# Performance work log

Measured on AMD Instinct MI355X. Metric: run time of the kernel, lower is better.

Reference implementation:

```python
import math
import jax
import jax.numpy as jnp
from jax import lax
import numpy as np

D_MODEL = 1024
BATCH = 4
SEQ = 4096
DEPTH = 4

GRID_W = 64
CTX_LEN = 256
EPS = 1e-6
N_BRANCH = 3
BRANCH_W = D_MODEL // 2
N_MOD = 9
D_FF = ((8 * D_MODEL // 3 + 255) // 256) * 256
CONV_W = 4
CONV_LEFT = 2
ML_HEADS = 4
ML_DV = BRANCH_W // ML_HEADS
ML_DK = ML_DV // 2
ML_QK = ML_HEADS * ML_DK
ML_V = BRANCH_W
ML_CHUNK = 64
LRU_WIDTH = BRANCH_W
LRU_BLOCKS = 8
LRU_BLOCK = LRU_WIDTH // LRU_BLOCKS
LRU_C = 8.0
DN_HEADS = 4
DN_DV = BRANCH_W // DN_HEADS
DN_DK = DN_DV
DN_K = DN_HEADS * DN_DK
DN_V = BRANCH_W
DN_CHUNK = 64
IN_WIDTHS = (ML_QK, ML_QK, ML_V, ML_V, 4 * ML_HEADS,
             LRU_WIDTH, LRU_WIDTH,
             DN_K, DN_K, DN_V, DN_V, 4 * DN_HEADS,
             N_BRANCH * D_MODEL)
D_IN = sum(IN_WIDTHS)


def rmsnorm(x, g):
    x32 = x.astype(jnp.float32)
    y = x32 * lax.rsqrt(jnp.mean(x32 * x32, axis=-1, keepdims=True) + EPS)
    return (y * g.astype(jnp.float32)).astype(x.dtype)


def l2norm(x):
    x32 = x.astype(jnp.float32)
    return (x32 * lax.rsqrt(jnp.sum(x32 * x32, axis=-1, keepdims=True) + EPS)).astype(x.dtype)


def modulate(x, g, shift, scale):
    return rmsnorm(x, g) * (1 + scale) + shift


def centred_conv(x, w):
    L = x.shape[1]
    xp = jnp.pad(x, ((0, 0), (CONV_LEFT, CONV_W - 1 - CONV_LEFT), (0, 0)))
    return sum(xp[:, j:j + L] * w[j] for j in range(CONV_W))


def to_chunks(a, T):
    B, L = a.shape[:2]
    return jnp.moveaxis(a.reshape((B, L // T, T) + a.shape[2:]), 1, 0)


def from_chunks(a):
    nc, B, T = a.shape[:3]
    return jnp.moveaxis(a, 0, 1).reshape((B, nc * T) + a.shape[3:])


def to_colmajor(a):
    B, S = a.shape[:2]
    rows = S // GRID_W
    a = a.reshape((B, rows, GRID_W) + a.shape[2:])
    return jnp.swapaxes(a, 1, 2).reshape((B, S) + a.shape[3:])


def from_colmajor(a):
    B, S = a.shape[:2]
    rows = S // GRID_W
    a = a.reshape((B, GRID_W, rows) + a.shape[2:])
    return jnp.swapaxes(a, 1, 2).reshape((B, S) + a.shape[3:])


def bidir_prefix(scan_fn, ctx_f, ctx_b, lat_f, lat_b, init):
    flip = lambda t: tuple(jnp.flip(a, axis=1) for a in t)
    st_f, yc_f = scan_fn(ctx_f, init)
    _, yl_f = scan_fn(lat_f, st_f)
    st_b, yc_b = scan_fn(flip(ctx_b), init)
    _, yl_b = scan_fn(flip(lat_b), st_b)
    return yc_f + jnp.flip(yc_b, axis=1), yl_f + jnp.flip(yl_b, axis=1)


def mlstm_scan(inp, state):
    dtype = inp[0].dtype
    q, k, v, ig, fg = (a.astype(jnp.float32) for a in inp)
    T = ML_CHUNK
    causal = jnp.tril(jnp.ones((T, T), dtype=bool))

    def step(carry, blk):
        C, n, m = carry
        qc, kc, vc, ic, fc = blk
        b = jnp.cumsum(jax.nn.log_sigmoid(fc), axis=1)
        logD = b[:, :, None, :] - b[:, None, :, :] + ic[:, None, :, :]
        logD = jnp.where(causal[None, :, :, None], logD, -jnp.inf)
        inter = b + m[:, None, :]
        m_t = jnp.maximum(inter, jnp.max(logD, axis=2))
        w_in = jnp.exp(inter - m_t)
        s = jnp.einsum('bthd,bshd->btsh', qc, kc) * jnp.exp(logD - m_t[:, :, None, :])
        num = jnp.einsum('btsh,bshv->bthv', s, vc) + w_in[..., None] * jnp.einsum('bthd,bhdv->bthv', qc, C)
        den = jnp.sum(s, axis=2) + w_in * jnp.einsum('bthd,bhd->bth', qc, n)
        h = num / jnp.maximum(jnp.abs(den), jnp.exp(-m_t))[..., None]
        bT = b[:, -1]
        log_ws = bT[:, None, :] - b + ic
        m_new = jnp.maximum(bT + m, jnp.max(log_ws, axis=1))
        ws = jnp.exp(log_ws - m_new[:, None, :])
        dec = jnp.exp(bT + m - m_new)
        C = dec[..., None, None] * C + jnp.einsum('bth,bthd,bthv->bhdv', ws, kc, vc)
        n = dec[..., None] * n + jnp.einsum('bth,bthd->bhd', ws, kc)
        return (C, n, m_new), h

    state, h = lax.scan(step, state, tuple(to_chunks(a, T) for a in (q, k, v, ig, fg)))
    return state, from_chunks(h).astype(dtype)


def _mlstm_prep(q, k, v, gt, gate_b):
    B, L, _ = q.shape
    q = q.reshape(B, L, ML_HEADS, ML_DK) * (ML_DK ** -0.5)
    k = k.reshape(B, L, ML_HEADS, ML_DK)
    v = v.reshape(B, L, ML_HEADS, ML_DV)
    gt = gt.reshape(B, L, 4, ML_HEADS) + gate_b
    return (q, k, v, gt[:, :, 0], gt[:, :, 2]), (q, k, v, gt[:, :, 1], gt[:, :, 3])


def _mlstm_out(h, o, norm_g):
    B, L = h.shape[:2]
    h = rmsnorm(h, norm_g.reshape(ML_HEADS, ML_DV)).reshape(B, L, ML_V)
    return h * jax.nn.sigmoid(o)


def mlstm_branch(pc, pl, gate_b, norm_g, with_ctx_out):
    fc, bc = _mlstm_prep(pc[0], pc[1], pc[2], pc[4], gate_b)
    fl, bl = _mlstm_prep(pl[0], pl[1], pl[2], pl[4], gate_b)
    B = pl[0].shape[0]
    init = (jnp.zeros((B, ML_HEADS, ML_DK, ML_DV), jnp.float32),
            jnp.zeros((B, ML_HEADS, ML_DK), jnp.float32),
            jnp.zeros((B, ML_HEADS), jnp.float32))
    hc, hl = bidir_prefix(mlstm_scan, fc, bc, fl, bl, init)
    yc = _mlstm_out(hc, pc[3], norm_g) if with_ctx_out else None
    return yc, _mlstm_out(hl, pl[3], norm_g)


def blockdiag(x, w):
    B, L, C = x.shape
    return jnp.einsum('blni,nij->blnj', x.reshape(B, L, LRU_BLOCKS, LRU_BLOCK), w).reshape(B, L, C)


def lru_scan(inp, h0):
    dtype = inp[1].dtype
    log_a, bx = (a.astype(jnp.float32) for a in inp)
    a = jnp.exp(log_a)
    bx = bx.at[:, 0].add(a[:, 0] * h0)
    comb = lambda l, r: (l[0] * r[0], r[0] * l[1] + r[1])
    _, h = lax.associative_scan(comb, (a, bx), axis=1)
    return h[:, -1], h.astype(dtype)


def _lru_prep(xb, conv_w, conv_b, w_a, b_a, w_x, b_x, lam):
    xc = centred_conv(xb, conv_w) + conv_b

    def direction(d):
        r = jax.nn.sigmoid(blockdiag(xc, w_a[d]) + b_a[d])
        i = jax.nn.sigmoid(blockdiag(xc, w_x[d]) + b_x[d])
        log_a = -LRU_C * jax.nn.softplus(-lam[d]) * r
        return (log_a, jnp.sqrt(-jnp.expm1(2 * log_a)) * (i * xc))

    return direction(0), direction(1)


def lru_branch(pc, pl, conv_w, conv_b, w_a, b_a, w_x, b_x, lam, with_ctx_out):
    fc, bc = _lru_prep(pc[0], conv_w, conv_b, w_a, b_a, w_x, b_x, lam)
    fl, bl = _lru_prep(pl[0], conv_w, conv_b, w_a, b_a, w_x, b_x, lam)
    init = jnp.zeros((pl[0].shape[0], LRU_WIDTH), jnp.float32)
    hc, hl = bidir_prefix(lru_scan, fc, bc, fl, bl, init)
    yc = hc * jax.nn.gelu(pc[1]) if with_ctx_out else None
    return yc, hl * jax.nn.gelu(pl[1])


def gdn_scan(inp, S0):
    dtype = inp[0].dtype
    q, k, v, g, beta = (a.astype(jnp.float32) for a in inp)
    T = DN_CHUNK
    incl = jnp.tril(jnp.ones((T, T), dtype=bool))
    strict = jnp.tril(jnp.ones((T, T), dtype=bool), -1)
    eye = jnp.eye(T, dtype=jnp.float32)

    def step(S, blk):
        qc, kc, vc, gc, bc = blk
        qc, kc, vc = (jnp.swapaxes(a, 1, 2) for a in (qc, kc, vc))
        gc, bc = jnp.swapaxes(gc, 1, 2), jnp.swapaxes(bc, 1, 2)
        G = jnp.cumsum(gc, axis=-1)
        diff = G[..., :, None] - G[..., None, :]
        gam = jnp.where(incl, jnp.exp(jnp.where(incl, diff, 0.0)), 0.0)
        A = jnp.where(strict, bc[..., :, None] * jnp.einsum('bhtd,bhsd->bhts', kc, kc) * gam, 0.0)
        rhs = jnp.concatenate([bc[..., None] * vc, bc[..., None] * kc * jnp.exp(G)[..., None]], axis=-1)
        sol = lax.linalg.triangular_solve(eye + A, rhs, left_side=True, lower=True, unit_diagonal=True)
        u, w = sol[..., :DN_DV], sol[..., DN_DV:]
        vnew = u - jnp.einsum('bhtk,bhkv->bhtv', w, S)
        o = (jnp.exp(G)[..., None] * jnp.einsum('bhtk,bhkv->bhtv', qc, S)
             + jnp.einsum('bhts,bhsv->bhtv', jnp.einsum('bhtk,bhsk->bhts', qc, kc) * gam, vnew))
        GT = G[..., -1]
        S = (jnp.exp(GT)[..., None, None] * S
             + jnp.einsum('bhs,bhsk,bhsv->bhkv', jnp.exp(GT[..., None] - G), kc, vnew))
        return S, jnp.swapaxes(o, 1, 2)

    S, o = lax.scan(step, S0, tuple(to_chunks(a, T) for a in (q, k, v, g, beta)))
    return S, from_chunks(o).astype(dtype)


def _gdn_prep(q, k, v, ba, conv_w, a_log, dt_bias):
    B, L, _ = q.shape
    qkv = jax.nn.silu(centred_conv(jnp.concatenate([q, k, v], axis=-1), conv_w))
    q, k, v = jnp.split(qkv, [DN_K, 2 * DN_K], axis=-1)
    q = l2norm(q.reshape(B, L, DN_HEADS, DN_DK)) * (DN_DK ** -0.5)
    k = l2norm(k.reshape(B, L, DN_HEADS, DN_DK))
    v = v.reshape(B, L, DN_HEADS, DN_DV)
    ba = ba.reshape(B, L, 4, DN_HEADS).astype(jnp.float32)
    beta = jax.nn.sigmoid(ba[:, :, 0:2])
    g = -jnp.exp(a_log.astype(jnp.float32)) * jax.nn.softplus(ba[:, :, 2:4] + dt_bias.astype(jnp.float32))
    return (q, k, v, g[:, :, 0], beta[:, :, 0]), (q, k, v, g[:, :, 1], beta[:, :, 1])


def _gdn_out(o, z, norm_g):
    B, L = o.shape[:2]
    z = z.reshape(B, L, DN_HEADS, DN_DV)
    return (rmsnorm(o, norm_g) * jax.nn.silu(z)).reshape(B, L, DN_V)


def dn_branch(pc, pl, conv_w, a_log, dt_bias, norm_g, with_ctx_out):
    fc, bc = _gdn_prep(pc[0], pc[1], pc[2], pc[4], conv_w, a_log, dt_bias)
    fl, bl = _gdn_prep(to_colmajor(pl[0]), to_colmajor(pl[1]), to_colmajor(pl[2]), to_colmajor(pl[4]),
# ... rest of the reference not shown
```

## Files before the change

### kernel.hip

```cpp
#include <hip/hip_runtime.h>
#include <hip/hip_cooperative_groups.h>
#include <cstdio>
namespace cg = cooperative_groups;

#define LAS __attribute__((address_space(3)))
#define DEVI __device__ __forceinline__
typedef unsigned short bf16_t;
typedef short bf16x8 __attribute__((ext_vector_type(8)));
typedef float f32x4 __attribute__((ext_vector_type(4)));
typedef float f32x2 __attribute__((ext_vector_type(2)));
typedef unsigned u32x4 __attribute__((ext_vector_type(4)));
typedef unsigned u32x2 __attribute__((ext_vector_type(2)));

constexpr int D = 1024, NBATCH = 4, SEQ = 4096, CTXL = 256, DEPTH = 4, DFF = 2816, DINP = 7936;
constexpr int MLAT = NBATCH * SEQ, MTOT = MLAT + NBATCH * CTXL;
constexpr int NCH = 68;
constexpr int C_MLQ = 0, C_MLK = 256, C_MLV = 512, C_MLO = 1024, C_MLG = 1536, C_LRX = 1552, C_LRY = 2064,
              C_DNQ = 2576, C_DNZ = 4112, C_DNBA = 4624, C_GATE = 4640, C_END = 7712;
constexpr float EPS = 1e-6f;

constexpr size_t SZ_WGU = (size_t)2 * DFF * D * 2, SZ_WDN = (size_t)D * DFF * 2;
constexpr size_t WS_MOD = 16384;
constexpr size_t WS_WGU = 1u << 20;
constexpr size_t WS_WDN = WS_WGU + 2 * SZ_WGU;
constexpr size_t WS_WIN = WS_WDN + 2 * SZ_WDN;
constexpr size_t WS_WBR = WS_WIN + (size_t)DINP * D * 2;
constexpr size_t WS_WOUT = WS_WBR + (size_t)3 * D * 512 * 2;
constexpr size_t WS_WLRU = WS_WOUT + (size_t)D * D * 2;
constexpr size_t WS_X = WS_WLRU + (size_t)32 * 64 * 64 * 2;
constexpr size_t WS_H = WS_X + (size_t)MTOT * D * 4;
constexpr size_t WS_Y = WS_H + (size_t)MTOT * D * 2;
constexpr size_t WS_P = WS_Y + (size_t)MTOT * D * 4;
constexpr size_t WS_GU = WS_P + (size_t)MTOT * DINP * 2;
constexpr size_t WS_GB = WS_GU + (size_t)2176 * 64 * 128 * 2;
constexpr size_t WS_GN = WS_GB + (size_t)2176 * 128 * 128 * 2;
constexpr size_t WS_SM = WS_GN + (size_t)2176 * 128 * 128 * 2;
constexpr size_t SM_GDEC = 0, SM_MN = 16384, SM_MSC = SM_MN + 2176 * 64 * 4, SM_MM = SM_MSC + 2176 * 8, SM_LAGG = SM_MM + 2176 * 4 + 1024;
constexpr size_t WS_YC = WS_SM + SM_LAGG + (size_t)2 * 4 * NCH * 512 * 2 * 4 + 4096;
constexpr size_t WS_GATES = WS_YC;
constexpr size_t WS_END = WS_GATES + (size_t)2 * 2176 * 320 * 4 + 4096;
constexpr int LDS_BYTES = 155648;
constexpr int REP_GU = 1, REP_DN = 1, REP_DNC = 1, REP_GEMM = 1, DRY_ROW = 0, REP_PREP = 1, REP_PREPSEQ = 1, REP_CVT = 1, REP_GDNP = 1, REP_MLP = 1, REP_LRU0 = 1;

struct Params { const float* in[25]; float* out; unsigned char* ws; };
struct PW { unsigned char* ws; };

#define CAS __attribute__((address_space(4)))
DEVI const float* pin(int i) { const CAS char* k = (const CAS char*)__builtin_amdgcn_kernarg_segment_ptr(); return *(const float* const volatile CAS*)(k + 8 * i); }
DEVI int opaque(int v) { asm volatile("" : "+v"(v)); return v; }
DEVI unsigned char* opq(unsigned char* p) { unsigned v = (unsigned)(size_t)(LAS unsigned char*)p; asm volatile("" : "+s"(v)); return (unsigned char*)(LAS unsigned char*)(size_t)v; }
DEVI LAS unsigned char* opql(LAS unsigned char* p) { unsigned v = (unsigned)(size_t)p; asm volatile("" : "+s"(v)); return (LAS unsigned char*)(size_t)v; }
DEVI unsigned char* opq64(unsigned char* p) { unsigned long long v = (unsigned long long)p; asm volatile("" : "+s"(v)); return (unsigned char*)v; }
#define MYTID opaque(wv * 64 + (int)__builtin_amdgcn_mbcnt_hi(~0u, __builtin_amdgcn_mbcnt_lo(~0u, 0u)))
DEVI float bf2f(bf16_t v) { return __uint_as_float(((unsigned)v) << 16); }
DEVI unsigned f2bf(float f) { unsigned u = __float_as_uint(f); return (u + 0x7fffu + ((u >> 16) & 1u)) >> 16; }
DEVI unsigned pk2(float lo, float hi) { return f2bf(lo) | (f2bf(hi) << 16); }
DEVI float sigm(float x) { return __builtin_amdgcn_rcpf(1.f + __expf(-x)); }
DEVI float silu(float x) { return x * sigm(x); }
DEVI float softplus(float x) { return x > 20.f ? x : log1pf(__expf(x)); }
DEVI float logsig(float x) { return fminf(x, 0.f) - log1pf(__expf(-fabsf(x))); }
DEVI float gelu_t(float x) { float u = 0.7978845608f * (x + 0.044715f * x * x * x); float e = __expf(2.f * u); return x * (1.f - __builtin_amdgcn_rcpf(e + 1.f)); }
DEVI float wsum(float v) { for (int o = 32; o > 0; o >>= 1) v += __shfl_xor(v, o, 64); return v; }
DEVI float wmax(float v) { for (int o = 32; o > 0; o >>= 1) v = fmaxf(v, __shfl_xor(v, o, 64)); return v; }
DEVI void unpack8(u32x4 r, float* f) {
    f[0] = __uint_as_float(r[0] << 16); f[1] = __uint_as_float(r[0] & 0xffff0000u); f[2] = __uint_as_float(r[1] << 16); f[3] = __uint_as_float(r[1] & 0xffff0000u);
// ... 199 lines not shown
    DEVI void operator()(const f32x4 (&acc)[2][2][4][2], const Unit& u, int wr, int wc, int fr, int fq) const {
        const int row0 = u.pm * BM + wr * 64 + fr;
#pragma unroll
        for (int bj = 0; bj < 2; ++bj) {
            const int c0 = u.pn * BM + bj * HALF + wc * 32 + 8 * fq;
            int kind = 0;
            if (c0 >= C_MLO && c0 < C_MLG) kind = 1; else if (c0 >= C_LRY && c0 < C_DNQ) kind = 2; else if (c0 >= C_DNZ && c0 < C_DNBA) kind = 3; else if (c0 >= C_GATE) kind = 1;
#define INPROJ_STORE(FN) _Pragma("unroll") for (int ai = 0; ai < 2; ++ai) _Pragma("unroll") for (int m = 0; m < 4; ++m) { float v[8]; \
                _Pragma("unroll") for (int n = 0; n < 2; ++n) _Pragma("unroll") for (int i = 0; i < 4; ++i) { const float x = acc[ai][bj][m][n][i]; v[n * 4 + i] = FN; } \
                *(u32x4*)(O + (size_t)(row0 + ai * HALF + m * 16) * ldc + c0) = pack8(v); }
            if (kind == 0) { INPROJ_STORE(x) } else if (kind == 1) { INPROJ_STORE(sigm(x)) } else if (kind == 2) { INPROJ_STORE(gelu_t(x)) } else { INPROJ_STORE(silu(x)) }
#undef INPROJ_STORE
        }
    }
};
struct EpiBranch {
    static constexpr bool PERM = false;
    const bf16_t* P; float* T; bf16_t* U;
    DEVI void operator()(const f32x4 (&acc)[2][2][4][2], const Unit& u, int wr, int wc, int fr, int fq) const {
        const int row0 = u.pm * BM + wr * 64 + fr, col0 = u.pn * BM + wc * 32 + 4 * fq; const int z = u.z;
#pragma unroll
        for (int ai = 0; ai < 2; ++ai)
#pragma unroll
            for (int m = 0; m < 4; ++m) { const size_t row = (size_t)(row0 + ai * HALF + m * 16);
#pragma unroll
                for (int bj = 0; bj < 2; ++bj)
#pragma unroll
                    for (int n = 0; n < 2; ++n) { const int col = col0 + bj * HALF + n * 16;
                        const u32x2 gr = *(const u32x2*)(P + row * DINP + C_GATE + z * D + col);
                        f32x4 a = acc[ai][bj][m][n];
                        a[0] *= __uint_as_float(gr[0] << 16); a[1] *= __uint_as_float(gr[0] & 0xffff0000u); a[2] *= __uint_as_float(gr[1] << 16); a[3] *= __uint_as_float(gr[1] & 0xffff0000u);
                        float* tp = T + row * D + col;
                        if (z == 0) *(f32x4*)tp = a;
                        else if (z == 1) { f32x4 o = *(f32x4*)tp; *(f32x4*)tp = o + a; }
                        else { f32x4 o = *(f32x4*)tp; o = o + a; u32x2 w; w[0] = pk2(o[0], o[1]); w[1] = pk2(o[2], o[3]); *(u32x2*)(U + row * D + col) = w; }
                    } }
    }
};
}

DEVI int tok_row(bool gdn, int dir, int b, int c, int t) {
    if (c < 4) { int p = c * 64 + t; if (dir) p = 255 - p; return MLAT + b * 256 + p; }
    int p = (c - 4) * 64 + t; if (dir) p = 4095 - p;
    const int s = gdn ? ((p & 63) * 64 + (p >> 6)) : p;
    return b * 4096 + s;
}
DEVI int pos_row(bool gdn, int b, bool isctx, int p) {
    if (isctx) { if (p < 0 || p >= 256) return -1; return MLAT + b * 256 + p; }
    if (p < 0 || p >= 4096) return -1;
    const int s = gdn ? ((p & 63) * 64 + (p >> 6)) : p;
    return b * 4096 + s;
}
DEVI int dir_chunk(int dir, int j) { return dir ? (j < 4 ? 3 - j : 71 - j) : j; }

DEVI int gu_rowmap(int s) {
    const int n = s >= DFF ? 1 : 0, a = s - n * DFF, pn = a >> 7, r = a & 127, wc = r >> 5, fq = (r >> 3) & 3, bj = (r >> 2) & 1, i = r & 3;
    return 256 * pn + 128 * bj + 32 * wc + 16 * n + 4 * fq + i;
}
DEVI void cvt_tile(const float* src, int ldsrc, int Nvalid, int k0, int n0, bf16_t* dst, int lddst, int mode, float* buf, int lane) {
// ... 66 lines not shown
        for (int r = 0; r < 32; ++r) {
            const f32x4 w = *(const f32x4*)(wp + (size_t)r * 9216);
#pragma unroll
            for (int v = 0; v < 5; ++v) { const float s = sC[v * 1024 + is * 32 + r];
#pragma unroll
                for (int e = 0; e < 4; ++e) acc[v][e] += s * w[e]; }
        }
#pragma unroll
        for (int v = 0; v < 5; ++v)
#pragma unroll
            for (int e = 0; e < 4; ++e) red[tid * 20 + v * 4 + e] = acc[v][e];
        __syncthreads();
        if (tid < 320) { const int v = tid >> 6, c = tid & 63; float s = 0.f;
            for (int k = 0; k < 32; ++k) s += red[(k * 16 + (c >> 2)) * 20 + v * 4 + (c & 3)];
            MOD[((size_t)(l * 5 + v)) * 9216 + col0 + c] = s + pin(5)[(size_t)l * 9216 + col0 + c]; }
        __syncthreads();
    }
}

DEVI void rowwise_phase(const PW& pw0, int mode, int nrows, int l, int kgate, float coef, int gpost_i, int ln, int gpre_i, int kshift, int nzc, int gwave, int nwaves, int lane, int dry = 0) {
    const PW p{opq64(pw0.ws)};
    float* X = (float*)(p.ws + WS_X); float* Xw = dry ? (float*)(p.ws + WS_GN) : X; const float* Y0 = (const float*)(p.ws + WS_Y); const float* YC = (const float*)(p.ws + WS_GB); bf16_t* H = dry ? (bf16_t*)(p.ws + WS_GU) : (bf16_t*)(p.ws + WS_H);
    const float* MOD = (const float*)(p.ws + WS_MOD);
    for (int row = gwave; row < nrows; row += nwaves) {
        const int v = row < MLAT ? (row >> 12) : 4;
        f32x4 x[4];
        if (mode == 0) {
            const float* src = row < MLAT ? pin(0) + (size_t)row * D : pin(2) + (size_t)(row - MLAT) * D;
#pragma unroll
            for (int i = 0; i < 4; ++i) x[i] = *(const f32x4*)(src + lane * 4 + 256 * i);
        } else {
            f32x4 y[4]; float ss = 0.f;
            const float* Y = YC + (size_t)(row - MLAT) * D; const bf16_t* Yl = (const bf16_t*)Y0 + (size_t)row * D;
            if (row >= MLAT) {
#pragma unroll
                for (int ih = 0; ih < 2; ++ih) {
                    f32x4 t[11][2];
#pragma unroll
                    for (int z = 0; z < 11; ++z)
#pragma unroll
                        for (int i2 = 0; i2 < 2; ++i2) t[z][i2] = z < nzc ? *(const f32x4*)(Y + (size_t)z * 1024 * D + lane * 4 + 256 * (ih * 2 + i2)) : (f32x4){0.f, 0.f, 0.f, 0.f};
#pragma unroll
                    for (int i2 = 0; i2 < 2; ++i2) { f32x4 a = t[0][i2];
#pragma unroll
                        for (int z = 1; z < 11; ++z) a = a + t[z][i2];
                        y[ih * 2 + i2] = a; }
                }
            }
#pragma unroll
            for (int i = 0; i < 4; ++i) { if (row < MLAT) { const u32x2 r2 = *(const u32x2*)(Yl + lane * 4 + 256 * i); y[i] = (f32x4){__uint_as_float(r2[0] << 16), __uint_as_float(r2[0] & 0xffff0000u), __uint_as_float(r2[1] << 16), __uint_as_float(r2[1] & 0xffff0000u)}; } x[i] = *(const f32x4*)(X + (size_t)row * D + lane * 4 + 256 * i); }
#pragma unroll
            for (int i = 0; i < 4; ++i) ss += y[i][0] * y[i][0] + y[i][1] * y[i][1] + y[i][2] * y[i][2] + y[i][3] * y[i][3];
            ss = wsum(ss); const float rs = rsqrtf(ss * (1.f / D) + EPS) * coef;
            const float* gp = pin(6) + ((size_t)l * 6 + gpost_i) * D; const float* gt = MOD + ((size_t)(l * 5 + v) * 9 + kgate) * D;
#pragma unroll
            for (int i = 0; i < 4; ++i) { const f32x4 g = *(const f32x4*)(gp + lane * 4 + 256 * i), m = *(const f32x4*)(gt + lane * 4 + 256 * i);
                x[i] = x[i] + m * (y[i] * rs * g); }
        }
        if (mode == 2) {
#pragma unroll
            for (int i = 0; i < 4; ++i) *(f32x4*)((float*)pin(25) + (size_t)row * D + lane * 4 + 256 * i) = x[i];
            continue;
        }
#pragma unroll
        for (int i = 0; i < 4; ++i) *(f32x4*)(Xw + (size_t)row * D + lane * 4 + 256 * i) = x[i];
        float ss = 0.f;
#pragma unroll
        for (int i = 0; i < 4; ++i) ss += x[i][0] * x[i][0] + x[i][1] * x[i][1] + x[i][2] * x[i][2] + x[i][3] * x[i][3];
        ss = wsum(ss); const float rs = rsqrtf(ss * (1.f / D) + EPS);
        const float* gp = pin(6) + ((size_t)ln * 6 + gpre_i) * D; const float* sh = MOD + ((size_t)(ln * 5 + v) * 9 + kshift) * D; const float* sc = sh + D;
#pragma unroll
        for (int i = 0; i < 4; ++i) { const f32x4 g = *(const f32x4*)(gp + lane * 4 + 256 * i), a = *(const f32x4*)(sh + lane * 4 + 256 * i), s = *(const f32x4*)(sc + lane * 4 + 256 * i);
            const f32x4 h = x[i] * rs * g * (s + 1.f) + a; u32x2 w; w[0] = pk2(h[0], h[1]); w[1] = pk2(h[2], h[3]);
            *(u32x2*)(H + (size_t)row * D + lane * 4 + 256 * i) = w; }
    }
}

DEVI void gdn_load(const bf16_t* P, const float* convw, int b, int c, int h, int dir, int want, bf16_t* sQ, bf16_t* sK, bf16_t* sKT, bf16_t* sVT, int tid) {
    const bool isctx = c < 4;
#pragma unroll
    for (int r = 0; r < 6; ++r) {
        const int task = tid + 512 * r, seg = r >> 1, rem = task & 1023, t = rem >> 4, cgp = rem & 15;
        if (seg == 0 && !(want & 1)) continue;
        if (seg == 1 && !(want & 6)) continue;
        if (seg == 2 && !(want & 8)) continue;
        int p = (isctx ? c : c - 4) * 64 + t; if (dir) p = (isctx ? 255 : 4095) - p;
        const int ch = seg * 512 + h * 128 + cgp * 8;
        float a[8];
#pragma unroll
        for (int e = 0; e < 8; ++e) a[e] = 0.f;
#pragma unroll
        for (int j = 0; j < 4; ++j) {
            const int row = pos_row(true, b, isctx, p + j - 2);
            if (row >= 0) {
                const u32x4 raw = *(const u32x4*)(P + (size_t)row * DINP + C_DNQ + ch); float x[8]; unpack8(raw, x);
                const f32x4 w0 = *(const f32x4*)(convw + j * 1536 + ch), w1 = *(const f32x4*)(convw + j * 1536 + ch + 4);
                a[0] += w0[0] * x[0]; a[1] += w0[1] * x[1]; a[2] += w0[2] * x[2]; a[3] += w0[3] * x[3];
// ... 190 lines not shown
            const int c = c0 + u;
            bf16x8 a[4]; const u32x2 ncur = nn[u]; const float dcur = dn[u];
#pragma unroll
            for (int kk = 0; kk < 4; ++kk) a[kk] = an[u][kk];
            u32x2 sw; sw[0] = pk2(acc[0], acc[1]); sw[1] = pk2(acc[2], acc[3]);
            bf16_t* sb = sS + (c & 1) * (16 * 136);
            *(u32x2*)(sb + fr * 136 + wid * 16 + fq * 4) = sw;
            *(u32x2*)(GN + (size_t)c * 16384 + noff) = sw;
            if (c + PF < NCH) {
#pragma unroll
                for (int kk = 0; kk < 4; ++kk) an[u][kk] = *(const bf16x8*)(GB + (size_t)(c + PF) * 16384 + aoff + kk * 32);
                nn[u] = *(const u32x2*)(GN + (size_t)(c + PF) * 16384 + noff); dn[u] = GDEC[c + PF];
            }
            lbar();
            acc[0] = dcur * acc[0] + __uint_as_float(ncur[0] << 16); acc[1] = dcur * acc[1] + __uint_as_float(ncur[0] & 0xffff0000u);
            acc[2] = dcur * acc[2] + __uint_as_float(ncur[1] << 16); acc[3] = dcur * acc[3] + __uint_as_float(ncur[1] & 0xffff0000u);
#pragma unroll
            for (int kk = 0; kk < 4; ++kk) acc = MFMA16(a[kk], ldfrag(sb, 136, 0, kk * 32, lane), acc);
        }
    }
    lbar();
}

DEVI void gdn_out_item(const PW& pw0, int l, int item, unsigned char* shm_in, int wv) {
    const PW p{opq64(pw0.ws)};
    unsigned char* shm = opq(shm_in);
    const int tid = MYTID, wid = __builtin_amdgcn_readfirstlane(tid >> 6), lane = tid & 63, fr = lane & 15, fq = lane >> 4;
    const int j = item % NCH, h = (item / NCH) & 3, b = item / (NCH * 4);
    bf16_t* P = (bf16_t*)(p.ws + WS_P);
    bf16_t* sQ = (bf16_t*)shm;
    bf16_t* sK = (bf16_t*)(shm + 17408);
    bf16_t* sST = (bf16_t*)(shm + 34816);
    bf16_t* sW = (bf16_t*)(shm + 69632);
    bf16_t* sVN = (bf16_t*)(shm + 87040);
    bf16_t* sA2 = (bf16_t*)(shm + 105472);
    float* sO = (float*)(shm + 114688);
    float* sc = (float*)(shm + 148480);
#pragma unroll 1
    for (int dir = 0; dir < 2; ++dir) {
        const int c = dir_chunk(dir, j);
        const int it2 = ((dir * 4 + b) * 4 + h) * NCH + c;
        if (tid < 257) sc[tid] = ((const float*)(p.ws + WS_GATES))[(size_t)it2 * 320 + tid];
        gdn_load(P, pin(19) + (size_t)l * 4 * 1536, b, c, h, dir, 1 | 2, sQ, sK, nullptr, nullptr, tid);
        const bf16_t* GS = (const bf16_t*)(p.ws + WS_GN) + (size_t)it2 * 16384;
        const bf16_t* GW = (const bf16_t*)(p.ws + WS_H) + (size_t)it2 * 8192;
        const bf16_t* GU = (const bf16_t*)(p.ws + WS_GU) + (size_t)it2 * 8192;
#pragma unroll
// ... 38 lines not shown
                for (int kk = 0; kk < 2; ++kk) a = MFMA16(ldfrag(sA2, 72, mt * 16, kk * 32, lane), ldfrag(sVN, 72, nt * 16, kk * 32, lane), a);
                const int e = nt * 16 + fr;
#pragma unroll
                for (int jj = 0; jj < 4; ++jj) { const int t = mt * 16 + fq * 4 + jj; const int i = dir ? 63 - t : t; if (dir) sO[i * 132 + e] += a[jj]; else sO[i * 132 + e] = a[jj]; }
            }
        }
        lbar();
    }
    {
        const int i = tid >> 3, e0 = (tid & 7) * 16;
        float v[16], ss = 0.f;
#pragma unroll
        for (int e = 0; e < 16; ++e) { v[e] = sO[i * 132 + e0 + e]; ss += v[e] * v[e]; }
        ss += __shfl_xor(ss, 1, 64); ss += __shfl_xor(ss, 2, 64); ss += __shfl_xor(ss, 4, 64);
        const float rs = rsqrtf(ss * (1.f / 128.f) + EPS);
        const int row = tok_row(true, 0, b, j, i);
        bf16_t* zp = P + (size_t)row * DINP + C_DNZ + h * 128 + e0;
        const float* g = pin(22) + l * 128 + e0;
#pragma unroll
        for (int half = 0; half < 2; ++half) {
            float z[8]; unpack8(*(const u32x4*)(zp + half * 8), z); float o[8];
#pragma unroll
            for (int e = 0; e < 8; ++e) o[e] = v[half * 8 + e] * rs * g[half * 8 + e] * z[e];
            *(u32x4*)(zp + half * 8) = pack8(o);
        }
    }
    lbar();
}

DEVI float ml_gates(const PW& p, const bf16_t* P, int l, int b, int c, int h, int dir, float* sc, int lane) {
    const int row = tok_row(false, dir, b, c, lane);
    const float ig = bf2f(P[(size_t)row * DINP + C_MLG + dir * 4 + h]) + pin(10)[l * 16 + dir * 4 + h];
    const float fg = bf2f(P[(size_t)row * DINP + C_MLG + (2 + dir) * 4 + h]) + pin(10)[l * 16 + (2 + dir) * 4 + h];
    float bb = logsig(fg);
#pragma unroll
    for (int o = 1; o < 64; o <<= 1) { const float t = __shfl_up(bb, o, 64); if (lane >= o) bb += t; }
    sc[lane] = bb; sc[64 + lane] = ig;
    return __shfl(bb, 63, 64);
}
DEVI void ml_prep_item(const PW& pw0, int l, int item, unsigned char* shm_in, int wv) {
    const PW p{opq64(pw0.ws)};
    unsigned char* shm = opq(shm_in);
    const int tid = MYTID, wid = __builtin_amdgcn_readfirstlane(tid >> 6), lane = tid & 63, fr = lane & 15, fq = lane >> 4;
    const int c = item % NCH, h = (item / NCH) & 3, b = (item / (NCH * 4)) & 3, dir = item / (NCH * 16);
    const bf16_t* P = (const bf16_t*)(p.ws + WS_P);
    bf16_t* sKT = (bf16_t*)shm;
    bf16_t* sVT = (bf16_t*)(shm + 9216);
// ... 35 lines not shown
    const float* MSC = (const float*)(p.ws + WS_SM + SM_MSC);
    float* MM = (float*)(p.ws + WS_SM + SM_MM);
    for (int g = gtid; g < 32 * 4096 + 32 * 32; g += nthreads) {
        const bool isn = g >= 32 * 4096; const int gg = isn ? g - 32 * 4096 : g;
        const int chain = isn ? gg >> 5 : gg >> 12, e2 = isn ? gg & 31 : gg & 4095;
        float* base = isn ? (float*)(p.ws + WS_SM + SM_MN) + (size_t)chain * NCH * 64 + e2 * 2 : (float*)(p.ws + WS_Y) + (size_t)chain * NCH * 8192 + e2 * 2;
        const int stride = isn ? 64 : 8192;
        float m = 0.f; f32x2 C = (f32x2){0.f, 0.f};
        for (int c0 = 0; c0 < NCH; c0 += 17) {
            f32x2 kv[17]; f32x2 sc[17];
#pragma unroll
            for (int u = 0; u < 17; ++u) { kv[u] = *(const f32x2*)(base + (size_t)(c0 + u) * stride); sc[u] = *(const f32x2*)(MSC + (chain * NCH + c0 + u) * 2); }
#pragma unroll
            for (int u = 0; u < 17; ++u) {
                *(f32x2*)(base + (size_t)(c0 + u) * stride) = C;
                if (!isn && e2 == 0) MM[chain * NCH + c0 + u] = m;
                const float mn = fmaxf(sc[u][0] + m, sc[u][1]);
                const float a = __expf(sc[u][0] + m - mn), s = __expf(sc[u][1] - mn);
                C = C * a + kv[u] * s; m = mn;
            }
        }
    }
}
DEVI void ml_out_item(const PW& pw0, int l, int item, unsigned char* shm_in, int wv) {
    const PW p{opq64(pw0.ws)};
    unsigned char* shm = opq(shm_in);
    const int tid = MYTID, wid = __builtin_amdgcn_readfirstlane(tid >> 6), lane = tid & 63, fr = lane & 15, fq = lane >> 4;
    const int j = item % NCH, h = (item / NCH) & 3, b = item / (NCH * 4);
    bf16_t* P = (bf16_t*)(p.ws + WS_P);
    bf16_t* sQ = (bf16_t*)shm;
    bf16_t* sK = (bf16_t*)(shm + 9216);
    bf16_t* sVT = (bf16_t*)(shm + 18432);
    bf16_t* sCT = (bf16_t*)(shm + 36864);
    bf16_t* sS = (bf16_t*)(shm + 55296);
    float* sO = (float*)(shm + 64512);
    float* sc = (float*)(shm + 98304);
#pragma unroll 1
    for (int dir = 0; dir < 2; ++dir) {
        const int c = dir_chunk(dir, j);
        const int it2 = ((dir * 4 + b) * 4 + h) * NCH + c;
        if (wid == 0) {
            const float* gp = (const float*)(p.ws + WS_GATES) + (size_t)(2176 + it2) * 320;
            const float m = ((const float*)(p.ws + WS_SM + SM_MM))[it2];
            const float bb = gp[lane], pm = gp[192 + lane];
            sc[lane] = bb; sc[64 + lane] = gp[64 + lane];
            const float mt = bb + fmaxf(m, pm);
            sc[128 + lane] = mt; sc[192 + lane] = __expf(bb + m - mt);
// ... 54 lines not shown
                const int e = nt * 16 + fr;
#pragma unroll
                for (int jj = 0; jj < 4; ++jj) { const int t = mt * 16 + fq * 4 + jj; const int i = dir ? 63 - t : t; const float hv = a[jj] * sc[256 + t];
                    if (dir) sO[i * 132 + e] += hv; else sO[i * 132 + e] = hv; }
            }
        }
        lbar();
    }
    {
        const int i = tid >> 3, e0 = (tid & 7) * 16;
        float v[16], ss = 0.f;
#pragma unroll
        for (int e = 0; e < 16; ++e) { v[e] = sO[i * 132 + e0 + e]; ss += v[e] * v[e]; }
        ss += __shfl_xor(ss, 1, 64); ss += __shfl_xor(ss, 2, 64); ss += __shfl_xor(ss, 4, 64);
        const float rs = rsqrtf(ss * (1.f / 128.f) + EPS);
        const int row = tok_row(false, 0, b, j, i);
        bf16_t* op = P + (size_t)row * DINP + C_MLO + h * 128 + e0;
        const float* g = pin(11) + l * 512 + h * 128 + e0;
#pragma unroll
        for (int half = 0; half < 2; ++half) {
            float z[8]; unpack8(*(const u32x4*)(op + half * 8), z); float o[8];
#pragma unroll
            for (int e = 0; e < 8; ++e) o[e] = v[half * 8 + e] * rs * g[half * 8 + e] * z[e];
            *(u32x4*)(op + half * 8) = pack8(o);
        }
    }
    lbar();
}

DEVI void lru_item(const PW& pw0, int l, int item, int mode, unsigned char* shm_in, int wv) {
    const PW p{opq64(pw0.ws)};
    unsigned char* shm = opq(shm_in);
    const int tid = MYTID, wid = __builtin_amdgcn_readfirstlane(tid >> 6), lane = tid & 63, fr = lane & 15, fq = lane >> 4;
    const int n4 = item & 3, j = (item >> 2) % NCH, b = (item >> 2) / NCH; const bool isctx = j < 4;
    bf16_t* P = (bf16_t*)(p.ws + WS_P);
    bf16_t* sX = (bf16_t*)shm;
    const int p0 = (isctx ? j : j - 4) * 64;
    const float* cw = pin(12) + (size_t)l * 4 * 512; const float* cb = pin(13) + (size_t)l * 512;
    {
        const int ch = lane * 8, i0 = wid * 8;
        f32x4 w[4][2];
#pragma unroll
        for (int jj = 0; jj < 4; ++jj) { w[jj][0] = *(const f32x4*)(cw + jj * 512 + ch); w[jj][1] = *(const f32x4*)(cw + jj * 512 + ch + 4); }
        const f32x4 b0 = *(const f32x4*)(cb + ch), b1 = *(const f32x4*)(cb + ch + 4);
        u32x4 raw[11];
#pragma unroll
        for (int r = 0; r < 11; ++r) { const int row = pos_row(false, b, isctx, p0 + i0 + r - 2);
            raw[r] = (u32x4){0u, 0u, 0u, 0u}; if (row >= 0) raw[r] = *(const u32x4*)(P + (size_t)row * DINP + C_LRX + ch); }
#pragma unroll
        for (int i = 0; i < 8; ++i) {
            float a[8] = {b0[0], b0[1], b0[2], b0[3], b1[0], b1[1], b1[2], b1[3]};
#pragma unroll
            for (int jj = 0; jj < 4; ++jj) { float x[8]; unpack8(raw[i + jj], x);
// ... 50 lines not shown
                float Pq[4], Hq[4];
#pragma unroll
                for (int q = 0; q < 4; ++q) { Pq[q] = __shfl(Pl, fr + 16 * q, 64); Hq[q] = __shfl(Hl, fr + 16 * q, 64); }
                if (mode == 0) {
#pragma unroll
                    for (int qi = 0; qi < 4; ++qi) { const int q = dir ? 3 - qi : qi; Hc = Pq[q] * Hc + Hq[q]; Pc = Pq[q] * Pc; }
                } else {
                    float hh = hin;
                    float hme = hin;
#pragma unroll
                    for (int qi = 0; qi < 4; ++qi) { const int q = dir ? 3 - qi : qi; if (q == fq) hme = hh; hh = Pq[q] * hh + Hq[q]; }
                    hin = hh;
#pragma unroll
                    for (int ji = 0; ji < 4; ++ji) { const int jj = dir ? 3 - ji : ji; hme = av[mt][jj] * hme + bv[mt][jj]; hsum[mt][jj] += hme; }
                }
            }
            if (mode == 0 && fq == 0) { LAGG[aidx * 2] = Pc; LAGG[aidx * 2 + 1] = Hc; }
        }
        if (mode == 1) {
#pragma unroll
            for (int mt = 0; mt < 4; ++mt)
#pragma unroll
                for (int jj = 0; jj < 4; ++jj) { const int i = mt * 16 + fq * 4 + jj; const int row = pos_row(false, b, isctx, p0 + i);
                    bf16_t* yp = P + (size_t)row * DINP + C_LRY + ch; *yp = (bf16_t)f2bf(hsum[mt][jj] * bf2f(*yp)); }
        }
    }
    lbar();
}
DEVI void lru_seq(const PW& pw0, int gtid, int nthreads) {
    const PW p{opq64(pw0.ws)};
    float* LAGG = (float*)(p.ws + WS_SM + SM_LAGG);
    for (int g = gtid; g < 4096; g += nthreads) {
        const int ch = g & 511, db = g >> 9;
        float h = 0.f;
        for (int c0 = 0; c0 < NCH; c0 += 17) {
            f32x2 v[17];
#pragma unroll
            for (int u = 0; u < 17; ++u) v[u] = *(const f32x2*)(LAGG + (((size_t)db * NCH + c0 + u) * 512 + ch) * 2);
#pragma unroll
            for (int u = 0; u < 17; ++u) { LAGG[(((size_t)db * NCH + c0 + u) * 512 + ch) * 2] = h; h = v[u][0] * h + v[u][1]; }
        }
    }
}

DEVI void gate_phase(const PW& pw0, int l, int gwave, int nwaves, int lane) {
    const PW p{opq64(pw0.ws)};
    const bf16_t* P = (const bf16_t*)(p.ws + WS_P);
// ... 95 lines not shown
    mod_phase(pw, shm, wv);
    { TIDS convert_phase(pw, 0, shm, gwave, nwaves, wid, lane); }
    }
    grid.sync();
    { TIDS rowwise_phase(pw, 0, MTOT, 0, 0, 0.f, 0, 0, 0, 0, 0, gwave, nwaves, lane); }
    gsync(bar, xst, G, wv);

#pragma unroll 1
    for (int l = 0; l < DEPTH; ++l) {
        const bool last = l == DEPTH - 1;
#pragma unroll 1
        for (int f = 0; f < 2; ++f) {
            if (f == 1) {
                { WSQ pg8::Gemm g{Hb, (const bf16_t*)(ws + WS_WIN), 68, 31, D, D, 1, 0, 0, 0, 0, D, 0}; pg8::Order S; S.init(68, 31, 1, G, blockIdx.x);
                  pg8::EpiInProj E{Pb, DINP}; for (int rep = 0; rep < REP_GEMM; ++rep) pg8::gemm_phase(lds, g, S, E, wv); }
                gsync(bar, xst, G, wv);
                { TIDS gate_phase(pw, l, gwave, nwaves, lane); }
                gsync(bar, xst, G, wv);
#pragma unroll 1
                for (int rep2 = 0; rep2 < REP_PREPSEQ; ++rep2) {
#pragma unroll 1
                for (int rep = 0; rep < REP_PREP; ++rep)
                {
                    for (int it = blockIdx.x; it < 2176; it += G) gdn_prep_item(pw, l, it, shm, wv);
                    for (int it = (blockIdx.x + G / 2) % G; it < 2176; it += G) ml_prep_item(pw, l, it, shm, wv);
                    for (int it = (blockIdx.x + G / 4) % G; it < 1088; it += G) lru_item(pw, l, it, 0, shm, wv);
                }
                gsync(bar, xst, G, wv);
                for (int u = blockIdx.x; u < 256; u += G) gdn_seq_unit(pw, u, shm, wv);
                { TIDS ml_seq(pw, gtid, nthreads); }
                { TIDS lru_seq(pw, gtid, nthreads); }
                gsync(bar, xst, G, wv);
                }
                for (int it = blockIdx.x; it < 1088; it += G) { if (last && (it % NCH) < 4) continue; gdn_out_item(pw, l, it, shm, wv); }
                for (int it = (blockIdx.x + G / 4) % G; it < 1088; it += G) { if (last && (it % NCH) < 4) continue; ml_out_item(pw, l, it, shm, wv); }
                for (int it = (blockIdx.x + G / 2) % G; it < 1088; it += G) { if (last && ((it >> 2) % NCH) < 4) continue; lru_item(pw, l, it, 1, shm, wv); }
                gsync(bar, xst, G, wv);
                const int nM = last ? 64 : 68;
                { WSQ pg8::Gemm g{Pb, (const bf16_t*)(ws + WS_WBR), nM, 4, 512, DINP, 3, C_MLO, C_LRY, C_DNZ, D * 512, 512, 0}; pg8::Order S; S.init(nM, 4, 3, G, blockIdx.x);
                  pg8::EpiBranch E{Pb, Yb, Hb}; for (int rep = 0; rep < REP_GEMM; ++rep) pg8::gemm_phase(lds, g, S, E, wv); }
                gsync(bar, xst, G, wv);
                { WSQ pg8::Gemm g{Hb, (const bf16_t*)(ws + WS_WOUT), 64, 4, D, D, 1, 0, 0, 0, 0, D, 0}; pg8::Order S; S.init(64, 4, 1, G, blockIdx.x);
                  pg8::EpiBf16Y E{(bf16_t*)Yb, D}; for (int rep = 0; rep < REP_GEMM; ++rep) pg8::gemm_phase(lds, g, S, E, wv); }
                if (!last) { WSQ pg8::Gemm g{Hb, (const bf16_t*)(ws + WS_WOUT), 4, 4, 256, D, 4, 0, 0, 0, 256, D, 256}; pg8::Order S; S.init(4, 4, 4, G, blockIdx.x, 64, 1);
                  pg8::EpiF32 E{(float*)(ws + WS_GB), D, MLAT, (size_t)1024 * D}; pg8::gemm_phase(lds, g, S, E, wv); }
                gsync(bar, xst, G, wv);
                { TIDS if (DRY_ROW) { rowwise_phase(pw, 1, nM * 256, l, 5, 1.f, 3, l, 4, 6, 4, gwave, nwaves, lane, 1); } rowwise_phase(pw, 1, nM * 256, l, 5, 1.f, 3, l, 4, 6, 4, gwave, nwaves, lane); }
                gsync(bar, xst, G, wv);
            }
            const int nM = (last && f == 1) ? 64 : 68;
            { WSQ pg8::Gemm g{Hb, (const bf16_t*)(ws + WS_WGU + f * SZ_WGU), nM, 22, D, D, 1, 0, 0, 0, 0, D, 0}; pg8::Order S; S.init(nM, 22, 1, G, blockIdx.x);
              pg8::EpiSwiGLU E{Pb, DFF}; for (int rep = 0; rep < REP_GU; ++rep) pg8::gemm_phase(lds, g, S, E, wv); }
            gsync(bar, xst, G, wv);
            { WSQ pg8::Gemm g{Pb, (const bf16_t*)(ws + WS_WDN + f * SZ_WDN), 64, 4, DFF, DFF, 1, 0, 0, 0, 0, DFF, 0}; pg8::Order S; S.init(64, 4, 1, G, blockIdx.x);
              pg8::EpiBf16Y E{(bf16_t*)Yb, D}; for (int rep = 0; rep < REP_DN; ++rep) pg8::gemm_phase(lds, g, S, E, wv); }
            if (nM == 68) { WSQ pg8::Gemm g{Pb, (const bf16_t*)(ws + WS_WDN + f * SZ_WDN), 4, 4, 256, DFF, 11, 0, 0, 0, 256, DFF, 256}; pg8::Order S; S.init(4, 4, 11, G, blockIdx.x, 64, 1);
              pg8::EpiF32 E{(float*)(ws + WS_GB), D, MLAT, (size_t)1024 * D}; for (int rep = 0; rep < REP_DNC; ++rep) pg8::gemm_phase(lds, g, S, E, wv); }
            gsync(bar, xst, G, wv);
            if (f == 0) { TIDS if (DRY_ROW) { rowwise_phase(pw, 1, nM * 256, l, 2, 0.5f, 1, l, 2, 3, 11, gwave, nwaves, lane, 1); } rowwise_phase(pw, 1, nM * 256, l, 2, 0.5f, 1, l, 2, 3, 11, gwave, nwaves, lane); }
            else if (!last) { { TIDS if (DRY_ROW) { rowwise_phase(pw, 1, nM * 256, l, 8, 0.5f, 5, l + 1, 0, 0, 11, gwave, nwaves, lane, 1); } rowwise_phase(pw, 1, nM * 256, l, 8, 0.5f, 5, l + 1, 0, 0, 11, gwave, nwaves, lane); } for (int rep = 0; rep < REP_CVT; ++rep) { TIDS convert_phase(pw, l + 1, shm, gwave, nwaves, wid, lane); } }
            else { TIDS rowwise_phase(pw, 2, MLAT, l, 8, 0.5f, 5, 0, 0, 0, 0, gwave, nwaves, lane); }
            gsync(bar, xst, G, wv);
        }
// ... 24 lines not shown
```

Baseline: 9.131 ms.

## Batch epilogue loads and prefetch next row in rowwise phase

The branch GEMM epilogue now issues all gate and accumulator loads for half a tile before doing any math or stores, so memory latency overlaps. The rowwise phase software-pipelines the next row's Y and X loads and hoists the parameter loads ahead of the reduction. The LRU output path splits its read-multiply and its write into two separate loops. The change also adds disabled dry-run and repeat knobs for profiling, and the extra prefetch registers may raise register pressure.

Measured after the change: 8.650 ms. -5.3%, faster.

```diff
diff --git a/kernel.hip b/kernel.hip
--- a/kernel.hip
+++ b/kernel.hip
@@ -40,7 +40,7 @@
 constexpr size_t WS_GATES = WS_YC;
 constexpr size_t WS_END = WS_GATES + (size_t)2 * 2176 * 320 * 4 + 4096;
 constexpr int LDS_BYTES = 155648;
-constexpr int REP_GU = 1, REP_DN = 1, REP_DNC = 1, REP_GEMM = 1, DRY_ROW = 0, REP_PREP = 1, REP_PREPSEQ = 1, REP_CVT = 1, REP_GDNP = 1, REP_MLP = 1, REP_LRU0 = 1;
+constexpr int REP_BR = 1, REP_GU = 1, REP_DN = 1, REP_DNC = 1, REP_GEMM = 1, DRY_ROW = 0, REP_PREP = 1, REP_PREPSEQ = 1, REP_CVT = 1, REP_GDNP = 1, REP_MLP = 1, REP_LRU0 = 1, DRY_GO = 0, DRY_MO = 0, DRY_LO = 0;
 
 struct Params { const float* in[25]; float* out; unsigned char* ws; };
 struct PW { unsigned char* ws; };
@@ -286,19 +286,29 @@
 #pragma unroll
         for (int ai = 0; ai < 2; ++ai)
 #pragma unroll
-            for (int m = 0; m < 4; ++m) { const size_t row = (size_t)(row0 + ai * HALF + m * 16);
-#pragma unroll
-                for (int bj = 0; bj < 2; ++bj)
-#pragma unroll
-                    for (int n = 0; n < 2; ++n) { const int col = col0 + bj * HALF + n * 16;
-                        const u32x2 gr = *(const u32x2*)(P + row * DINP + C_GATE + z * D + col);
-                        f32x4 a = acc[ai][bj][m][n];
-                        a[0] *= __uint_as_float(gr[0] << 16); a[1] *= __uint_as_float(gr[0] & 0xffff0000u); a[2] *= __uint_as_float(gr[1] << 16); a[3] *= __uint_as_float(gr[1] & 0xffff0000u);
-                        float* tp = T + row * D + col;
-                        if (z == 0) *(f32x4*)tp = a;
-                        else if (z == 1) { f32x4 o = *(f32x4*)tp; *(f32x4*)tp = o + a; }
-                        else { f32x4 o = *(f32x4*)tp; o = o + a; u32x2 w; w[0] = pk2(o[0], o[1]); w[1] = pk2(o[2], o[3]); *(u32x2*)(U + row * D + col) = w; }
-                    } }
+            for (int mh = 0; mh < 2; ++mh) {
+                u32x2 gr[2][2][2]; f32x4 tv[2][2][2];
+#pragma unroll
+                for (int mm = 0; mm < 2; ++mm) { const size_t row = (size_t)(row0 + ai * HALF + (mh * 2 + mm) * 16);
+#pragma unroll
+                    for (int bj = 0; bj < 2; ++bj)
+#pragma unroll
+                        for (int n = 0; n < 2; ++n) { const int col = col0 + bj * HALF + n * 16;
+                            gr[mm][bj][n] = *(const u32x2*)(P + row * DINP + C_GATE + z * D + col);
+                            tv[mm][bj][n] = (f32x4){0.f, 0.f, 0.f, 0.f};
+                            if (z > 0) tv[mm][bj][n] = *(const f32x4*)(T + row * D + col); } }
+#pragma unroll
+                for (int mm = 0; mm < 2; ++mm) { const size_t row = (size_t)(row0 + ai * HALF + (mh * 2 + mm) * 16);
+#pragma unroll
+                    for (int bj = 0; bj < 2; ++bj)
+#pragma unroll
+                        for (int n = 0; n < 2; ++n) { const int col = col0 + bj * HALF + n * 16;
+                            const u32x2 g2 = gr[mm][bj][n]; f32x4 a = acc[ai][bj][mh * 2 + mm][n];
+                            a[0] *= __uint_as_float(g2[0] << 16); a[1] *= __uint_as_float(g2[0] & 0xffff0000u); a[2] *= __uint_as_float(g2[1] << 16); a[3] *= __uint_as_float(g2[1] & 0xffff0000u);
+                            a = a + tv[mm][bj][n];
+                            if (z < 2) *(f32x4*)(T + row * D + col) = a;
+                            else { u32x2 w; w[0] = pk2(a[0], a[1]); w[1] = pk2(a[2], a[3]); *(u32x2*)(U + row * D + col) = w; } } }
+            }
     }
 };
 }
@@ -411,57 +421,85 @@
     const PW p{opq64(pw0.ws)};
     float* X = (float*)(p.ws + WS_X); float* Xw = dry ? (float*)(p.ws + WS_GN) : X; const float* Y0 = (const float*)(p.ws + WS_Y); const float* YC = (const float*)(p.ws + WS_GB); bf16_t* H = dry ? (bf16_t*)(p.ws + WS_GU) : (bf16_t*)(p.ws + WS_H);
     const float* MOD = (const float*)(p.ws + WS_MOD);
+    const int co = lane * 4;
+    u32x2 yq[4]; f32x4 xq[4];
+#pragma unroll
+    for (int i = 0; i < 4; ++i) { yq[i] = (u32x2){0u, 0u}; xq[i] = (f32x4){0.f, 0.f, 0.f, 0.f}; }
+    if (mode != 0 && gwave < nrows && gwave < MLAT) {
+#pragma unroll
+        for (int i = 0; i < 4; ++i) { yq[i] = *(const u32x2*)((const bf16_t*)Y0 + (size_t)gwave * D + co + 256 * i); xq[i] = *(const f32x4*)(X + (size_t)gwave * D + co + 256 * i); }
+    }
     for (int row = gwave; row < nrows; row += nwaves) {
         const int v = row < MLAT ? (row >> 12) : 4;
-        f32x4 x[4];
+        f32x4 x[4], y[4];
+        f32x4 pg[4], pm[4], qg[4], qa[4], qs[4];
         if (mode == 0) {
             const float* src = row < MLAT ? pin(0) + (size_t)row * D : pin(2) + (size_t)(row - MLAT) * D;
 #pragma unroll
-            for (int i = 0; i < 4; ++i) x[i] = *(const f32x4*)(src + lane * 4 + 256 * i);
+            for (int i = 0; i < 4; ++i) x[i] = *(const f32x4*)(src + co + 256 * i);
+        {
+            const float* gp = pin(6) + ((size_t)l * 6 + gpost_i) * D; const float* gt = MOD + ((size_t)(l * 5 + v) * 9 + kgate) * D;
+            const float* gq = pin(6) + ((size_t)ln * 6 + gpre_i) * D; const float* sh = MOD + ((size_t)(ln * 5 + v) * 9 + kshift) * D; const float* sc = sh + D;
+#pragma unroll
+            for (int i = 0; i < 4; ++i) { pg[i] = *(const f32x4*)(gp + co + 256 * i); pm[i] = *(const f32x4*)(gt + co + 256 * i);
+                qg[i] = *(const f32x4*)(gq + co + 256 * i); qa[i] = *(const f32x4*)(sh + co + 256 * i); qs[i] = *(const f32x4*)(sc + co + 256 * i); }
+        }
         } else {
-            f32x4 y[4]; float ss = 0.f;
-            const float* Y = YC + (size_t)(row - MLAT) * D; const bf16_t* Yl = (const bf16_t*)Y0 + (size_t)row * D;
             if (row >= MLAT) {
+                const float* Y = YC + (size_t)(row - MLAT) * D;
 #pragma unroll
                 for (int ih = 0; ih < 2; ++ih) {
                     f32x4 t[11][2];
 #pragma unroll
                     for (int z = 0; z < 11; ++z)
 #pragma unroll
-                        for (int i2 = 0; i2 < 2; ++i2) t[z][i2] = z < nzc ? *(const f32x4*)(Y + (size_t)z * 1024 * D + lane * 4 + 256 * (ih * 2 + i2)) : (f32x4){0.f, 0.f, 0.f, 0.f};
+                        for (int i2 = 0; i2 < 2; ++i2) t[z][i2] = z < nzc ? *(const f32x4*)(Y + (size_t)z * 1024 * D + co + 256 * (ih * 2 + i2)) : (f32x4){0.f, 0.f, 0.f, 0.f};
 #pragma unroll
                     for (int i2 = 0; i2 < 2; ++i2) { f32x4 a = t[0][i2];
 #pragma unroll
                         for (int z = 1; z < 11; ++z) a = a + t[z][i2];
                         y[ih * 2 + i2] = a; }
                 }
-            }
-#pragma unroll
-            for (int i = 0; i < 4; ++i) { if (row < MLAT) { const u32x2 r2 = *(const u32x2*)(Yl + lane * 4 + 256 * i); y[i] = (f32x4){__uint_as_float(r2[0] << 16), __uint_as_float(r2[0] & 0xffff0000u), __uint_as_float(r2[1] << 16), __uint_as_float(r2[1] & 0xffff0000u)}; } x[i] = *(const f32x4*)(X + (size_t)row * D + lane * 4 + 256 * i); }
+#pragma unroll
+                for (int i = 0; i < 4; ++i) x[i] = *(const f32x4*)(X + (size_t)row * D + co + 256 * i);
+            } else {
+#pragma unroll
+                for (int i = 0; i < 4; ++i) { const u32x2 r2 = yq[i]; x[i] = xq[i];
+                    y[i] = (f32x4){__uint_as_float(r2[0] << 16), __uint_as_float(r2[0] & 0xffff0000u), __uint_as_float(r2[1] << 16), __uint_as_float(r2[1] & 0xffff0000u)}; }
+            }
+        {
+            const float* gp = pin(6) + ((size_t)l * 6 + gpost_i) * D; const float* gt = MOD + ((size_t)(l * 5 + v) * 9 + kgate) * D;
+            const float* gq = pin(6) + ((size_t)ln * 6 + gpre_i) * D; const float* sh = MOD + ((size_t)(ln * 5 + v) * 9 + kshift) * D; const float* sc = sh + D;
+#pragma unroll
+            for (int i = 0; i < 4; ++i) { pg[i] = *(const f32x4*)(gp + co + 256 * i); pm[i] = *(const f32x4*)(gt + co + 256 * i);
+                qg[i] = *(const f32x4*)(gq + co + 256 * i); qa[i] = *(const f32x4*)(sh + co + 256 * i); qs[i] = *(const f32x4*)(sc + co + 256 * i); }
+        }
+            const int nxt = row + nwaves;
+            if (nxt < nrows && nxt < MLAT) {
+#pragma unroll
+                for (int i = 0; i < 4; ++i) { yq[i] = *(const u32x2*)((const bf16_t*)Y0 + (size_t)nxt * D + co + 256 * i); xq[i] = *(const f32x4*)(X + (size_t)nxt * D + co + 256 * i); }
+            }
+            float ss = 0.f;
 #pragma unroll
             for (int i = 0; i < 4; ++i) ss += y[i][0] * y[i][0] + y[i][1] * y[i][1] + y[i][2] * y[i][2] + y[i][3] * y[i][3];
             ss = wsum(ss); const float rs = rsqrtf(ss * (1.f / D) + EPS) * coef;
-            const float* gp = pin(6) + ((size_t)l * 6 + gpost_i) * D; const float* gt = MOD + ((size_t)(l * 5 + v) * 9 + kgate) * D;
-#pragma unroll
-            for (int i = 0; i < 4; ++i) { const f32x4 g = *(const f32x4*)(gp + lane * 4 + 256 * i), m = *(const f32x4*)(gt + lane * 4 + 256 * i);
-                x[i] = x[i] + m * (y[i] * rs * g); }
+#pragma unroll
+            for (int i = 0; i < 4; ++i) x[i] = x[i] + pm[i] * (y[i] * rs * pg[i]);
         }
         if (mode == 2) {
 #pragma unroll
-            for (int i = 0; i < 4; ++i) *(f32x4*)((float*)pin(25) + (size_t)row * D + lane * 4 + 256 * i) = x[i];
+            for (int i = 0; i < 4; ++i) *(f32x4*)((float*)pin(25) + (size_t)row * D + co + 256 * i) = x[i];
             continue;
         }
 #pragma unroll
-        for (int i = 0; i < 4; ++i) *(f32x4*)(Xw + (size_t)row * D + lane * 4 + 256 * i) = x[i];
+        for (int i = 0; i < 4; ++i) *(f32x4*)(Xw + (size_t)row * D + co + 256 * i) = x[i];
         float ss = 0.f;
 #pragma unroll
         for (int i = 0; i < 4; ++i) ss += x[i][0] * x[i][0] + x[i][1] * x[i][1] + x[i][2] * x[i][2] + x[i][3] * x[i][3];
         ss = wsum(ss); const float rs = rsqrtf(ss * (1.f / D) + EPS);
-        const float* gp = pin(6) + ((size_t)ln * 6 + gpre_i) * D; const float* sh = MOD + ((size_t)(ln * 5 + v) * 9 + kshift) * D; const float* sc = sh + D;
-#pragma unroll
-        for (int i = 0; i < 4; ++i) { const f32x4 g = *(const f32x4*)(gp + lane * 4 + 256 * i), a = *(const f32x4*)(sh + lane * 4 + 256 * i), s = *(const f32x4*)(sc + lane * 4 + 256 * i);
-            const f32x4 h = x[i] * rs * g * (s + 1.f) + a; u32x2 w; w[0] = pk2(h[0], h[1]); w[1] = pk2(h[2], h[3]);
-            *(u32x2*)(H + (size_t)row * D + lane * 4 + 256 * i) = w; }
+#pragma unroll
+        for (int i = 0; i < 4; ++i) { const f32x4 h = x[i] * rs * qg[i] * (qs[i] + 1.f) + qa[i]; u32x2 w; w[0] = pk2(h[0], h[1]); w[1] = pk2(h[2], h[3]);
+            *(u32x2*)(H + (size_t)row * D + co + 256 * i) = w; }
     }
 }
 
@@ -698,7 +736,7 @@
     lbar();
 }
 
-DEVI void gdn_out_item(const PW& pw0, int l, int item, unsigned char* shm_in, int wv) {
+DEVI void gdn_out_item(const PW& pw0, int l, int item, unsigned char* shm_in, int wv, int dry = 0) {
     const PW p{opq64(pw0.ws)};
     unsigned char* shm = opq(shm_in);
     const int tid = MYTID, wid = __builtin_amdgcn_readfirstlane(tid >> 6), lane = tid & 63, fr = lane & 15, fq = lane >> 4;
@@ -783,7 +821,8 @@
             float z[8]; unpack8(*(const u32x4*)(zp + half * 8), z); float o[8];
 #pragma unroll
             for (int e = 0; e < 8; ++e) o[e] = v[half * 8 + e] * rs * g[half * 8 + e] * z[e];
-            *(u32x4*)(zp + half * 8) = pack8(o);
+            bf16_t* zd = dry ? (bf16_t*)(p.ws + WS_GB) + (size_t)row * 512 + h * 128 + e0 : zp;
+            *(u32x4*)(zd + half * 8) = pack8(o);
         }
     }
     lbar();
@@ -865,7 +904,7 @@
         }
     }
 }
-DEVI void ml_out_item(const PW& pw0, int l, int item, unsigned char* shm_in, int wv) {
+DEVI void ml_out_item(const PW& pw0, int l, int item, unsigned char* shm_in, int wv, int dry = 0) {
     const PW p{opq64(pw0.ws)};
     unsigned char* shm = opq(shm_in);
     const int tid = MYTID, wid = __builtin_amdgcn_readfirstlane(tid >> 6), lane = tid & 63, fr = lane & 15, fq = lane >> 4;
@@ -966,13 +1005,14 @@
             float z[8]; unpack8(*(const u32x4*)(op + half * 8), z); float o[8];
 #pragma unroll
             for (int e = 0; e < 8; ++e) o[e] = v[half * 8 + e] * rs * g[half * 8 + e] * z[e];
-            *(u32x4*)(op + half * 8) = pack8(o);
-        }
-    }
-    lbar();
-}
-
-DEVI void lru_item(const PW& pw0, int l, int item, int mode, unsigned char* shm_in, int wv) {
+            bf16_t* od = dry ? (bf16_t*)(p.ws + WS_GB) + (size_t)row * 512 + h * 128 + e0 : op;
+            *(u32x4*)(od + half * 8) = pack8(o);
+        }
+    }
+    lbar();
+}
+
+DEVI void lru_item(const PW& pw0, int l, int item, int mode, unsigned char* shm_in, int wv, int dry = 0) {
     const PW p{opq64(pw0.ws)};
     unsigned char* shm = opq(shm_in);
     const int tid = MYTID, wid = __builtin_amdgcn_readfirstlane(tid >> 6), lane = tid & 63, fr = lane & 15, fq = lane >> 4;
@@ -1069,7 +1109,12 @@
             for (int mt = 0; mt < 4; ++mt)
 #pragma unroll
                 for (int jj = 0; jj < 4; ++jj) { const int i = mt * 16 + fq * 4 + jj; const int row = pos_row(false, b, isctx, p0 + i);
-                    bf16_t* yp = P + (size_t)row * DINP + C_LRY + ch; *yp = (bf16_t)f2bf(hsum[mt][jj] * bf2f(*yp)); }
+                    hsum[mt][jj] *= bf2f(P[(size_t)row * DINP + C_LRY + ch]); }
+#pragma unroll
+            for (int mt = 0; mt < 4; ++mt)
+#pragma unroll
+                for (int jj = 0; jj < 4; ++jj) { const int i = mt * 16 + fq * 4 + jj; const int row = pos_row(false, b, isctx, p0 + i);
+                    bf16_t* yp = P + (size_t)row * DINP + C_LRY + ch; bf16_t* yd = dry ? (bf16_t*)(p.ws + WS_GB) + (size_t)row * 512 + ch : yp; *yd = (bf16_t)f2bf(hsum[mt][jj]); }
         }
     }
     lbar();
@@ -1211,9 +1256,9 @@
 #pragma unroll 1
                 for (int rep = 0; rep < REP_PREP; ++rep)
                 {
-                    for (int it = blockIdx.x; it < 2176; it += G) gdn_prep_item(pw, l, it, shm, wv);
-                    for (int it = (blockIdx.x + G / 2) % G; it < 2176; it += G) ml_prep_item(pw, l, it, shm, wv);
-                    for (int it = (blockIdx.x + G / 4) % G; it < 1088; it += G) lru_item(pw, l, it, 0, shm, wv);
+                    for (int it = blockIdx.x; it < 2176; it += G) for (int r3 = 0; r3 < REP_GDNP; ++r3) gdn_prep_item(pw, l, it, shm, wv);
+                    for (int it = (blockIdx.x + G / 2) % G; it < 2176; it += G) for (int r3 = 0; r3 < REP_MLP; ++r3) ml_prep_item(pw, l, it, shm, wv);
+                    for (int it = (blockIdx.x + G / 4) % G; it < 1088; it += G) for (int r3 = 0; r3 < REP_LRU0; ++r3) lru_item(pw, l, it, 0, shm, wv);
                 }
                 gsync(bar, xst, G, wv);
                 for (int u = blockIdx.x; u < 256; u += G) gdn_seq_unit(pw, u, shm, wv);
@@ -1221,13 +1266,13 @@
                 { TIDS lru_seq(pw, gtid, nthreads); }
                 gsync(bar, xst, G, wv);
                 }
-                for (int it = blockIdx.x; it < 1088; it += G) { if (last && (it % NCH) < 4) continue; gdn_out_item(pw, l, it, shm, wv); }
-                for (int it = (blockIdx.x + G / 4) % G; it < 1088; it += G) { if (last && (it % NCH) < 4) continue; ml_out_item(pw, l, it, shm, wv); }
-                for (int it = (blockIdx.x + G / 2) % G; it < 1088; it += G) { if (last && ((it >> 2) % NCH) < 4) continue; lru_item(pw, l, it, 1, shm, wv); }
+                for (int it = blockIdx.x; it < 1088; it += G) { if (last && (it % NCH) < 4) continue; if (DRY_GO) gdn_out_item(pw, l, it, shm, wv, 1); gdn_out_item(pw, l, it, shm, wv); }
+                for (int it = (blockIdx.x + G / 4) % G; it < 1088; it += G) { if (last && (it % NCH) < 4) continue; if (DRY_MO) ml_out_item(pw, l, it, shm, wv, 1); ml_out_item(pw, l, it, shm, wv); }
+                for (int it = (blockIdx.x + G / 2) % G; it < 1088; it += G) { if (last && ((it >> 2) % NCH) < 4) continue; if (DRY_LO) lru_item(pw, l, it, 1, shm, wv, 1); lru_item(pw, l, it, 1, shm, wv); }
                 gsync(bar, xst, G, wv);
                 const int nM = last ? 64 : 68;
                 { WSQ pg8::Gemm g{Pb, (const bf16_t*)(ws + WS_WBR), nM, 4, 512, DINP, 3, C_MLO, C_LRY, C_DNZ, D * 512, 512, 0}; pg8::Order S; S.init(nM, 4, 3, G, blockIdx.x);
-                  pg8::EpiBranch E{Pb, Yb, Hb}; for (int rep = 0; rep < REP_GEMM; ++rep) pg8::gemm_phase(lds, g, S, E, wv); }
+                  pg8::EpiBranch E{Pb, Yb, Hb}; for (int rep = 0; rep < REP_BR; ++rep) pg8::gemm_phase(lds, g, S, E, wv); }
                 gsync(bar, xst, G, wv);
                 { WSQ pg8::Gemm g{Hb, (const bf16_t*)(ws + WS_WOUT), 64, 4, D, D, 1, 0, 0, 0, 0, D, 0}; pg8::Order S; S.init(64, 4, 1, G, blockIdx.x);
                   pg8::EpiBf16Y E{(bf16_t*)Yb, D}; for (int rep = 0; rep < REP_GEMM; ++rep) pg8::gemm_phase(lds, g, S, E, wv); }
```
